# Performance work log

Hardware: AMD Instinct MI355X
Metric: run time of the kernel (lower is better)

Reference implementation:

```python
"""Two-layer hybrid decoder trunk with parallel head groups (Hymba-style) and adaLN conditioning.

Each layer:
  mixer sub-layer : h = RMSNorm(x)*(1+scale)+shift ; p = h @ W_in (one combined projection whose
                    columns are partitioned among three head groups)
                    A: chunked causal spatial gating unit (gMLP), 4 heads x 64
                    B: Griffin recurrent block (causal conv4 + RG-LRU), 6 blocks x 64
                    C: RWKV-7 time mixing (data-dependent decay, generalized delta-rule state), 6 heads x 64
                    y = concat(A,B,C) @ W_out ; x = x + gate * y
  channel sub-layer: h = RMSNorm(x)*(1+scale)+shift ; x = x + gate * ConvGLU-FFN(h)
Final RMSNorm.
Inputs : x (BATCH, SEQ, D_MODEL) f32, c (BATCH, D_MODEL) f32, per-layer weights stacked on a DEPTH axis.
Output : (BATCH, SEQ, D_MODEL).
"""
import jax, jax.numpy as jnp
from jax import lax

D_MODEL = 1024
BATCH = 8
SEQ = 4096
DEPTH = 2

HEAD_DIM = 64
D_A = D_MODEL // 4
D_B = 3 * D_MODEL // 8
D_C = 3 * D_MODEL // 8
D_MIX = D_A + D_B + D_C
N_HEADS_A = D_A // HEAD_DIM
N_BLOCKS_B = D_B // HEAD_DIM
N_HEADS_C = D_C // HEAD_DIM
CHUNK = 128
CONV_B = 4
LRU_C = 8.0
LORA_W = 64
LORA_A = 64
LORA_G = 128
D_FF = 2816
CONV_FF = 3
N_MOD = 6
EPS = 1e-6
LN_EPS = 1e-5
GN_EPS = 64e-5
P_A = 2 * D_A
P_B = 2 * D_B
P_C = 3 * D_C + LORA_W + LORA_A + LORA_G
P_IN = P_A + P_B + P_C


def rms_norm(x, g):
    xf = x.astype(jnp.float32)
    y = xf * lax.rsqrt(jnp.mean(xf * xf, axis=-1, keepdims=True) + EPS)
    return (y * g.astype(jnp.float32)).astype(x.dtype)


def causal_dwconv(x, w, b):
    k_w = w.shape[0]
    s = x.shape[1]
    xp = jnp.pad(x, ((0, 0), (k_w - 1, 0), (0, 0)))
    y = b + w[0] * xp[:, 0:s]
    for j in range(1, k_w):
        y = y + w[j] * xp[:, j:j + s]
    return y


def token_shift(x):
    return jnp.pad(x[:, :-1], ((0, 0), (1, 0), (0, 0)))


def chunked_sgu(p, ln_g, ln_b, w_s, b_s):
    z = jax.nn.gelu(p)
    u, v = jnp.split(z, 2, axis=-1)
    vf = v.astype(jnp.float32)
    mu = jnp.mean(vf, axis=-1, keepdims=True)
    var = jnp.mean(jnp.square(vf - mu), axis=-1, keepdims=True)
    v = ((vf - mu) * lax.rsqrt(var + LN_EPS) * ln_g.astype(jnp.float32) + ln_b.astype(jnp.float32)).astype(p.dtype)
    bn, s, _ = v.shape
    v = v.reshape(bn, s // CHUNK, CHUNK, N_HEADS_A, HEAD_DIM)
    mask = jnp.tril(jnp.ones((CHUNK, CHUNK), dtype=bool))
    w = jnp.where(mask, w_s, 0.0)
    mixed = jnp.einsum('hts,bnshd->bnthd', w, v) + b_s.T[None, None, :, :, None]
    return u * mixed.reshape(bn, s, D_A)


def rg_lru_block(p, conv_w, conv_b, w_ra, b_ra, w_ix, b_ix, lam):
    xr, yg = jnp.split(p, 2, axis=-1)
    xr = causal_dwconv(xr, conv_w, conv_b)
    bn, s, _ = xr.shape
    xh = xr.reshape(bn, s, N_BLOCKS_B, HEAD_DIM)
    r = jax.nn.sigmoid(jnp.einsum('bshi,hij->bshj', xh, w_ra).reshape(bn, s, D_B) + b_ra)
    i = jax.nn.sigmoid(jnp.einsum('bshi,hij->bshj', xh, w_ix).reshape(bn, s, D_B) + b_ix)
    log_a = (-LRU_C * r.astype(jnp.float32)) * jax.nn.softplus(-lam.astype(jnp.float32))
    a = jnp.exp(log_a)
    bterm = jnp.sqrt(-jnp.expm1(2.0 * log_a)) * (i * xr).astype(jnp.float32)

    def combine(left, right):
        a1, b1 = left
        a2, b2 = right
        return a1 * a2, a2 * b1 + b2

    _, h = lax.associative_scan(combine, (a, bterm), axis=1)
    return jax.nn.gelu(yg) * h.astype(p.dtype)


def rwkv7_time_mix(p, mu, w0, w2, a0, a2, g2, k_k, k_a, r_k, ln_w, ln_b):
    p = p + (token_shift(p) - p) * mu
    r, k, v, xw, xa, xg = jnp.split(
        p, [D_C, 2 * D_C, 3 * D_C, 3 * D_C + LORA_W, 3 * D_C + LORA_W + LORA_A], axis=-1)
    w = -jax.nn.softplus(-(w0 + jnp.tanh(xw) @ w2)) - 0.5
    decay = jnp.exp(-jnp.exp(w.astype(jnp.float32)))
    a = jax.nn.sigmoid(a0 + xa @ a2)
    g = jax.nn.sigmoid(xg) @ g2
    bn, s, _ = r.shape

    def heads(t):
        return t.astype(jnp.float32).reshape(bn, s, N_HEADS_C, HEAD_DIM)

    kk = heads(k * k_k)
    kk = kk * lax.rsqrt(jnp.maximum(jnp.sum(kk * kk, axis=-1, keepdims=True), 1e-24))
    k = k * (1.0 + (a - 1.0) * k_a)
    rh, kh, vh, wh, ah = heads(r), heads(k), heads(v), heads(decay), heads(a)

    def step(state, inp):
        r_t, w_t, k_t, v_t, kk_t, a_t = inp
        sa = jnp.einsum('bhvk,bhk->bhv', state, kk_t)
        state = (state * w_t[:, :, None, :]
                 - sa[..., :, None] * (kk_t * a_t)[..., None, :]
                 + v_t[..., :, None] * k_t[..., None, :])
        return state, jnp.einsum('bhvk,bhk->bhv', state, r_t)

    seq_first = [jnp.moveaxis(t, 1, 0) for t in (rh, wh, kh, vh, kk, ah)]
    state0 = jnp.zeros((bn, N_HEADS_C, HEAD_DIM, HEAD_DIM), jnp.float32)
    _, out = lax.scan(step, state0, tuple(seq_first))
    out = jnp.moveaxis(out, 0, 1)
    mean = jnp.mean(out, axis=-1, keepdims=True)
    var = jnp.mean(jnp.square(out - mean), axis=-1, keepdims=True)
    out = ((out - mean) * lax.rsqrt(var + GN_EPS) * ln_w.astype(jnp.float32).reshape(N_HEADS_C, HEAD_DIM)
           + ln_b.astype(jnp.float32).reshape(N_HEADS_C, HEAD_DIM))
    bonus = jnp.sum(rh * kh * r_k.astype(jnp.float32), axis=-1, keepdims=True) * vh
    out = (out + bonus).reshape(bn, s, D_C).astype(p.dtype)
    return out * g


def conv_glu_ffn(h, w_up, conv_w, conv_b, w_down):
    gate, val = jnp.split(h @ w_up, 2, axis=-1)
    gate = causal_dwconv(gate, conv_w, conv_b)
    return (jax.nn.silu(gate) * val) @ w_down


def setup_inputs(seed: int = 0) -> dict:
    key = jax.random.key(seed)
    ks = jax.random.split(key, 40)
    f32 = jnp.float32
    nrm = lambda k, shape, s: jax.random.normal(k, shape, f32) * s
    L = DEPTH
    u_a = jax.random.uniform(ks[15], (L, D_B), f32, 0.9, 0.999)
    s_a = u_a ** (1.0 / LRU_C)
    return {
        "x": nrm(ks[0], (BATCH, SEQ, D_MODEL), 1.0),
        "c": nrm(ks[1], (BATCH, D_MODEL), 1.0),
        "w_mod": nrm(ks[2], (L, D_MODEL, N_MOD * D_MODEL), 0.5 * D_MODEL ** -0.5),
        "b_mod": nrm(ks[3], (L, N_MOD * D_MODEL), 0.02),
        "norm_mix": 1.0 + nrm(ks[4], (L, D_MODEL), 0.02),
        "w_in": nrm(ks[5], (L, D_MODEL, P_IN), D_MODEL ** -0.5),
        "w_out": nrm(ks[6], (L, D_MIX, D_MODEL), D_MIX ** -0.5),
        "sgu_ln_g": 1.0 + nrm(ks[7], (L, D_A), 0.02),
        "sgu_ln_b": nrm(ks[8], (L, D_A), 0.02),
        "sgu_w": nrm(ks[9], (L, N_HEADS_A, CHUNK, CHUNK), 0.05),
        "sgu_b": 1.0 + nrm(ks[10], (L, N_HEADS_A, CHUNK), 0.02),
        "lru_conv_w": nrm(ks[11], (L, CONV_B, D_B), CONV_B ** -0.5),
        "lru_conv_b": nrm(ks[12], (L, D_B), 0.02),
        "lru_w_a": nrm(ks[13], (L, N_BLOCKS_B, HEAD_DIM, HEAD_DIM), HEAD_DIM ** -0.5),
        "lru_b_a": nrm(ks[14], (L, D_B), 0.02),
        "lru_w_x": nrm(ks[16], (L, N_BLOCKS_B, HEAD_DIM, HEAD_DIM), HEAD_DIM ** -0.5),
        "lru_b_x": nrm(ks[17], (L, D_B), 0.02),
        "lru_lambda": jnp.log(s_a) - jnp.log1p(-s_a),
        "rwkv_mu": jax.random.uniform(ks[18], (L, P_C), f32, 0.0, 1.0),
        "rwkv_w0": jax.random.uniform(ks[19], (L, D_C), f32, -6.0, -1.0),
        "rwkv_w2": nrm(ks[20], (L, LORA_W, D_C), 0.5 * LORA_W ** -0.5),
        "rwkv_a0": nrm(ks[21], (L, D_C), 0.1),
        "rwkv_a2": nrm(ks[22], (L, LORA_A, D_C), 0.5 * LORA_A ** -0.5),
        "rwkv_g2": nrm(ks[23], (L, LORA_G, D_C), LORA_G ** -0.5),
        "rwkv_k_k": 0.85 + nrm(ks[24], (L, D_C), 0.02),
        "rwkv_k_a": 1.0 + nrm(ks[25], (L, D_C), 0.02),
        "rwkv_r_k": nrm(ks[26], (L, N_HEADS_C, HEAD_DIM), 0.1),
        "rwkv_ln_w": 1.0 + nrm(ks[27], (L, D_C), 0.02),
        "rwkv_ln_b": nrm(ks[28], (L, D_C), 0.02),
        "norm_ffn": 1.0 + nrm(ks[29], (L, D_MODEL), 0.02),
        "ffn_w_up": nrm(ks[30], (L, D_MODEL, 2 * D_FF), D_MODEL ** -0.5),
        "ffn_conv_w": nrm(ks[31], (L, CONV_FF, D_FF), CONV_FF ** -0.5),
        "ffn_conv_b": nrm(ks[32], (L, D_FF), 0.02),
        "ffn_w_down": nrm(ks[33], (L, D_FF, D_MODEL), D_FF ** -0.5),
        "norm_final": 1.0 + nrm(ks[34], (D_MODEL,), 0.02),
    }


def reference(x, c, w_mod, b_mod, norm_mix, w_in, w_out,
              sgu_ln_g, sgu_ln_b, sgu_w, sgu_b,
              lru_conv_w, lru_conv_b, lru_w_a, lru_b_a, lru_w_x, lru_b_x, lru_lambda,
              rwkv_mu, rwkv_w0, rwkv_w2, rwkv_a0, rwkv_a2, rwkv_g2, rwkv_k_k, rwkv_k_a,
              rwkv_r_k, rwkv_ln_w, rwkv_ln_b,
              norm_ffn, ffn_w_up, ffn_conv_w, ffn_conv_b, ffn_w_down, norm_final):
    c_act = jax.nn.silu(c)
    for l in range(DEPTH):
        mod = c_act @ w_mod[l] + b_mod[l]
        sh1, sc1, gt1, sh2, sc2, gt2 = [m[:, None, :] for m in jnp.split(mod, N_MOD, axis=-1)]
        h = rms_norm(x, norm_mix[l]) * (1.0 + sc1) + sh1
        p = h @ w_in[l]
        p_a, p_b, p_c = jnp.split(p, [P_A, P_A + P_B], axis=-1)
        y_a = chunked_sgu(p_a, sgu_ln_g[l], sgu_ln_b[l], sgu_w[l], sgu_b[l])
        y_b = rg_lru_block(p_b, lru_conv_w[l], lru_conv_b[l], lru_w_a[l], lru_b_a[l],
                           lru_w_x[l], lru_b_x[l], lru_lambda[l])
        y_c = rwkv7_time_mix(p_c, rwkv_mu[l], rwkv_w0[l], rwkv_w2[l], rwkv_a0[l], rwkv_a2[l],
                             rwkv_g2[l], rwkv_k_k[l], rwkv_k_a[l], rwkv_r_k[l],
                             rwkv_ln_w[l], rwkv_ln_b[l])
        y = jnp.concatenate([y_a, y_b, y_c], axis=-1) @ w_out[l]
        x = x + gt1 * y
        h = rms_norm(x, norm_ffn[l]) * (1.0 + sc2) + sh2
        x = x + gt2 * conv_glu_ffn(h, ffn_w_up[l], ffn_conv_w[l], ffn_conv_b[l], ffn_w_down[l])
    return rms_norm(x, norm_final)
```

## Files before the change

kernel.hip:

```cpp
#include <hip/hip_runtime.h>
#include <hip/hip_cooperative_groups.h>
#include <cstdio>
#include <cstdint>
namespace pg8 {
#define PG8_LAS __attribute__((address_space(3)))
typedef unsigned short bf16_t;
typedef short bf16x8 __attribute__((ext_vector_type(8)));
typedef float f32x4 __attribute__((ext_vector_type(4)));
typedef unsigned u32x4 __attribute__((ext_vector_type(4)));
constexpr int BM = 256, BK = 64, HALF = 128, HTB = HALF * BK * 2  , STAGE_BYTES = 8 * HTB, NXCD = 8, WGM = 8;

__host__ __device__ __forceinline__ int lds_byte(int r, int c) { const int st = (r >> 4) * 2 + (c >> 5), rr = r & 15, cc = c & 31, ob = rr * 64 + cc * 2; return st * 1024 + (ob ^ (((ob >> 9) & 1) << 5)); }
__host__ __device__ __forceinline__ void stage_rc(int b, int& R, int& C) { const int st = b / 1024, sb = b % 1024, swz = sb ^ (((sb >> 9) & 1) << 5); R = (st >> 1) * 16 + swz / 64; C = (st & 1) * 32 + (swz % 64) / 2; }
__host__ __device__ __forceinline__ int perm32(int rho) { const int n = rho >> 4, i = rho & 15; return 8 * (i >> 2) + 4 * n + (i & 3); }

struct Unit { int pm, pn; };
struct Gemm { const bf16_t* A; const bf16_t* Bt; int M, N, K; };

struct StaticOrder {
    int nM, nN, nwg, G, c;
    __host__ __device__ void init(int M, int N, int G_, int c_) { nM = M / BM; nN = N / BM; nwg = nM * nN; G = G_; c = c_; }
    __host__ __device__ bool next(int i, Unit& u) const {
        const long L = (long)i * G + c; if (L >= nwg) return false;
        int wgid = (int)L; { const int q = nwg / NXCD, r = nwg % NXCD, xcd = wgid % NXCD, off = wgid / NXCD; wgid = (xcd < r ? xcd * (q + 1) : r * (q + 1) + (xcd - r) * q) + off; }
// ... 28 lines not shown
        for (int bj = 0; bj < 2; ++bj)
#pragma unroll
            for (int n = 0; n < 2; ++n) bv[bj][n] = bias ? *(const f32x4*)(bias + bcol0 + bj * HALF + 4 * n) : (f32x4){0.f, 0.f, 0.f, 0.f};
#pragma unroll
        for (int ai = 0; ai < 2; ++ai)
#pragma unroll
            for (int m = 0; m < 4; ++m) { bf16_t* rowp = base + (size_t)(row0 + ai * HALF + m * 16) * ldc + col0;
#pragma unroll
                for (int bj = 0; bj < 2; ++bj) { f32x4 v0 = acc[ai][bj][m][0] + bv[bj][0], v1 = acc[ai][bj][m][1] + bv[bj][1];
                    if (ACT == 1) { f32x2 a = gelu_pk((f32x2){v0[0], v0[1]}), b = gelu_pk((f32x2){v0[2], v0[3]}), c = gelu_pk((f32x2){v1[0], v1[1]}), d = gelu_pk((f32x2){v1[2], v1[3]});
                        v0 = (f32x4){a.x, a.y, b.x, b.y}; v1 = (f32x4){c.x, c.y, d.x, d.y}; }
                    v0 = v0 * sc; v1 = v1 * sc; u32x4 w; w.x = cvt_pk_bf16(v0[0], v0[1]); w.y = cvt_pk_bf16(v0[2], v0[3]); w.z = cvt_pk_bf16(v1[0], v1[1]); w.w = cvt_pk_bf16(v1[2], v1[3]);
                    *(u32x4*)(rowp + bj * HALF) = w; } }
    }
};

struct EpiRes {
    static constexpr bool PERM = false, AFTER_DRAIN = false;
    const float* base; float* out; int ldc; const float* gate; int gate_ld; int rows_per_batch;
    __device__ __forceinline__ void operator()(const f32x4 (&acc)[2][2][4][2], const Unit& u, int wr, int wc, int fr, int fq) const {
        const int row0 = u.pm * BM + wr * 64 + fr, col0 = u.pn * BM + wc * 32 + 4 * fq;
        const float* gp = gate + (size_t)((u.pm * BM) / rows_per_batch) * gate_ld + col0;
        f32x4 gv[2][2];
#pragma unroll
        for (int bj = 0; bj < 2; ++bj)
#pragma unroll
            for (int n = 0; n < 2; ++n) gv[bj][n] = *(const f32x4*)(gp + bj * HALF + n * 16);
        f32x4 pre[3][2][2];
#define ER_LOAD(slot, g_) do { const size_t off_ = (size_t)(row0 + ((g_) >> 2) * HALF + ((g_) & 3) * 16) * ldc + col0; _Pragma("unroll") for (int bj = 0; bj < 2; ++bj) _Pragma("unroll") for (int n = 0; n < 2; ++n) pre[slot][bj][n] = *(const f32x4*)(base + off_ + bj * HALF + n * 16); } while (0)
        ER_LOAD(0, 0); ER_LOAD(1, 1);
#pragma unroll
        for (int g = 0; g < 8; ++g) { const int ai = g >> 2, m = g & 3; const size_t off = (size_t)(row0 + ai * HALF + m * 16) * ldc + col0;
            if (g + 2 < 8) ER_LOAD((g + 2) % 3, g + 2);
#pragma unroll
            for (int bj = 0; bj < 2; ++bj)
#pragma unroll
                for (int n = 0; n < 2; ++n) *(f32x4*)(out + off + bj * HALF + n * 16) = pre[g % 3][bj][n] + gv[bj][n] * acc[ai][bj][m][n]; }
#undef ER_LOAD
    }
};
struct EpiGV {
    static constexpr bool PERM = true, AFTER_DRAIN = false;
    bf16_t* G; bf16_t* V; int ldc;
    __device__ __forceinline__ void operator()(const f32x4 (&acc)[2][2][4][2], const Unit& u, int wr, int wc, int fr, int fq) const {
        const int row0 = u.pm * BM + wr * 64 + fr, col0 = u.pn * HALF + wc * 32 + 8 * fq;
#pragma unroll
        for (int ai = 0; ai < 2; ++ai)
#pragma unroll
            for (int m = 0; m < 4; ++m) { const size_t off = (size_t)(row0 + ai * HALF + m * 16) * ldc + col0;
#pragma unroll
                for (int bj = 0; bj < 2; ++bj) { const f32x4 v0 = acc[ai][bj][m][0], v1 = acc[ai][bj][m][1];
                    u32x4 w; w.x = cvt_pk_bf16(v0[0], v0[1]); w.y = cvt_pk_bf16(v0[2], v0[3]); w.z = cvt_pk_bf16(v1[0], v1[1]); w.w = cvt_pk_bf16(v1[2], v1[3]);
                    *(u32x4*)((bj ? V : G) + off) = w; } }
    }
};
template <class Epi, class Sched, bool ALIGN_EPI = false, bool SP2 = false>
__device__ __forceinline__ void gemm_phase(PG8_LAS unsigned char* lds, const Gemm g, const Sched& S, const Epi& E) {
    int tid_ = threadIdx.x; asm volatile("" : "+v"(tid_));
    const int tid = tid_, wid = __builtin_amdgcn_readfirstlane(tid >> 6), lane = tid & 63, wr = wid >> 2, wc = wid & 3, fr = lane & 15, fq = lane >> 4;
    const int K = g.K, nt = K / BK;
    unsigned voffA[2], voffB[2];
#pragma unroll
    for (int i = 0; i < 2; ++i) { int R, C; stage_rc(tid * 16 + i * 8192, R, C); const int Rb = Epi::PERM ? ((R & ~31) + perm32(R & 31)) : R;
        voffA[i] = (unsigned)(R * K + C) * 2u; voffB[i] = (unsigned)(Rb * K + C) * 2u; }
    const size_t kstep = (size_t)(BK * 2);
    const size_t hstep = (size_t)HALF * K * 2;
    const size_t tstep = 2 * hstep;
    const unsigned ldsw = (unsigned)wid * 1024u;
    const int aoff = lds_byte(wr * 64 + fr, fq * 8), boff = lds_byte(wc * 32 + fr, fq * 8);
#define PG8_SA(b, h) (((b) * 2 + (h)) * HTB)
#define PG8_SB(b, h) ((4 + (b) * 2 + (h)) * HTB)
#define PG8_STAGE(bufoff, gbase, voff) do { _Pragma("unroll") for (int _i = 0; _i < 2; ++_i) \
        __builtin_amdgcn_global_load_lds((const unsigned*)((const char*)(gbase) + (voff)[_i]), (PG8_LAS unsigned*)(lds + (bufoff) + ldsw + _i * 8192), 16, 0, 0); } while (0)
#define PG8_LDA(dst, b, h) do { _Pragma("unroll") for (int m = 0; m < 4; ++m) _Pragma("unroll") for (int k = 0; k < 2; ++k) dst[m][k] = *(const PG8_LAS bf16x8*)(lds + PG8_SA(b, h) + aoff + m * 2048 + k * 1024); } while (0)
#define PG8_LDB(dst, b, h) do { _Pragma("unroll") for (int n = 0; n < 2; ++n) _Pragma("unroll") for (int k = 0; k < 2; ++k) dst[n][k] = *(const PG8_LAS bf16x8*)(lds + PG8_SB(b, h) + boff + n * 2048 + k * 1024); } while (0)
#define PG8_MMA(ai, bj, At, Bt) do { __builtin_amdgcn_s_setprio(1); _Pragma("unroll") for (int m = 0; m < 4; ++m) _Pragma("unroll") for (int n = 0; n < 2; ++n) _Pragma("unroll") for (int k = 0; k < 2; ++k) \
        acc[ai][bj][m][n] = __builtin_amdgcn_mfma_f32_16x16x32_bf16(Bt[n][k], At[m][k], acc[ai][bj][m][n], 0, 0, 0); __builtin_amdgcn_s_setprio(0); } while (0)
#define PG8_WAIT_V(n) asm volatile("s_waitcnt vmcnt(" #n ")" ::: "memory")
#define PG8_WAIT_L(n) asm volatile("s_waitcnt lgkmcnt(" #n ")" ::: "memory")
#define PG8_BAR __builtin_amdgcn_s_barrier()
#define PG8_SCHED __builtin_amdgcn_sched_barrier(0)
    Unit cur, nxt; int ui = 0;
    if (!S.next(0, cur)) return;
    f32x4 acc[2][2][4][2];
#pragma unroll
    for (int a = 0; a < 2; ++a)
#pragma unroll
        for (int b = 0; b < 2; ++b)
#pragma unroll
            for (int m = 0; m < 4; ++m)
#pragma unroll
                for (int n = 0; n < 2; ++n) acc[a][b][m][n] = (f32x4){0.f, 0.f, 0.f, 0.f};
    bf16x8 At[4][2], B0[2][2], B1[2][2];
    const char* cA = (const char*)g.A + (size_t)cur.pm * tstep; const char* cB = (const char*)g.Bt + (size_t)cur.pn * tstep;
    S.a_ready(cur);
    if constexpr (SP2) {
        PG8_STAGE(PG8_SB(0, 0), cB, voffB); PG8_STAGE(PG8_SB(0, 1), cB + hstep, voffB); PG8_STAGE(PG8_SA(0, 0), cA, voffA); PG8_STAGE(PG8_SA(0, 1), cA + hstep, voffA);
        if (wr == 1) PG8_BAR;
        PG8_WAIT_V(2); PG8_BAR;
        PG8_STAGE(PG8_SB(1, 0), cB + kstep, voffB); PG8_STAGE(PG8_SA(1, 0), cA + kstep, voffA); PG8_STAGE(PG8_SB(1, 1), cB + hstep + kstep, voffB);
        PG8_WAIT_V(6); PG8_BAR;
    } else {
        PG8_STAGE(PG8_SB(0, 0), cB, voffB); PG8_STAGE(PG8_SA(0, 0), cA, voffA); PG8_STAGE(PG8_SB(0, 1), cB + hstep, voffB); PG8_STAGE(PG8_SA(0, 1), cA + hstep, voffA);
        if (wr == 1) PG8_BAR;
        PG8_WAIT_V(4); PG8_BAR;
        PG8_STAGE(PG8_SB(1, 0), cB + kstep, voffB); PG8_STAGE(PG8_SA(1, 0), cA + kstep, voffA); PG8_STAGE(PG8_SB(1, 1), cB + hstep + kstep, voffB);
// ... 45 lines not shown
            for (int b = 0; b < 2; ++b)
#pragma unroll
                for (int m = 0; m < 4; ++m)
#pragma unroll
                    for (int n = 0; n < 2; ++n) acc[a][b][m][n] = (f32x4){0.f, 0.f, 0.f, 0.f};
        cur = nxt; cA = nA; cB = nB; ++ui;
        if constexpr (ALIGN_EPI) { if (wr == 1) PG8_BAR; }
    }
    PG8_WAIT_V(0);
    if constexpr (!ALIGN_EPI) { if (wr == 0) PG8_BAR; }
    PG8_BAR;
    if constexpr (Epi::AFTER_DRAIN) { E.fused(acc, cur, wr, wc, fr, fq, lds, wid, lane); S.done(cur); }
#undef PG8_SA
#undef PG8_SB
#undef PG8_STAGE
#undef PG8_LDA
#undef PG8_LDB
#undef PG8_MMA
#undef PG8_WAIT_V
#undef PG8_WAIT_L
#undef PG8_BAR
#undef PG8_SCHED
}
}

namespace cg = cooperative_groups;
#ifndef MK_MODE
#define MK_MODE 2
#endif
constexpr int NWAVES = 8;

constexpr int NB = 8, SEQ = 4096, DM = 1024, NL = 2;
constexpr int M = NB * SEQ;
constexpr int PIN = 2688, PINP = 2816;
constexpr int DFF = 2816, DUP = 2 * DFF;
constexpr int DA = 256, DB = 384, DC = 384;
constexpr int NMOD = 6 * DM;
constexpr int PC_OFF = 1280;
constexpr int NPHASE = 22;

constexpr size_t MiB = 1u << 20;
constexpr size_t WS_CTL = 0, CTL_ZERO_BYTES = 64 * 1024;
constexpr size_t WS_SMALL = 1 * MiB;
constexpr size_t SM_SGUW = 0, SM_LRUWA = 256 * 1024, SM_LRUWX = 352 * 1024, SM_RW2 = 448 * 1024, SM_RA2 = 544 * 1024, SM_RG2 = 640 * 1024;
constexpr size_t WS_MOD = 2 * MiB;
constexpr size_t WS_LRUS = 3 * MiB;
constexpr size_t WS_WIN = 4 * MiB, WS_WOUT = 15 * MiB, WS_WUP = 19 * MiB, WS_WDN = 41 * MiB;
constexpr size_t WS_HY = 64 * MiB;
constexpr size_t WS_P = 128 * MiB;
constexpr size_t WS_UV = 304 * MiB;
constexpr size_t WS_R = 304 * MiB, WS_K = 328 * MiB, WS_V = 352 * MiB, WS_KK = 376 * MiB, WS_BV = 400 * MiB;
constexpr size_t WS_WD = 424 * MiB;
constexpr size_t WS_Q2 = 472 * MiB;
constexpr size_t WS_END = 512 * MiB;
static_assert(WS_Q2 + (size_t)M * 384 * 2 <= WS_END && WS_UV + (size_t)M * DFF * 2 <= WS_END && WS_P + (size_t)M * PINP * 2 <= WS_UV, "d_ws map");
static_assert(WS_WDN + (size_t)NL * DM * DFF * 2 <= WS_HY && WS_WIN + (size_t)NL * PINP * DM * 2 <= WS_WOUT && WS_WUP + (size_t)NL * DUP * DM * 2 <= WS_WDN, "weights map");
constexpr int CW_BAR = 1024;

constexpr int RING_BYTES = 131072;
constexpr int LDSCTL_OFF = RING_BYTES, MISC_OFF = LDSCTL_OFF + 320;
constexpr int LDS_BYTES = 147456;

#define GAS __attribute__((address_space(1)))
#define LAS __attribute__((address_space(3)))
typedef unsigned short bf16;
typedef float f32x4 __attribute__((ext_vector_type(4)));
typedef float f32x2 __attribute__((ext_vector_type(2)));
typedef float f32x16 __attribute__((ext_vector_type(16)));
typedef short bf16x8 __attribute__((ext_vector_type(8)));
typedef unsigned u32x2 __attribute__((ext_vector_type(2)));
typedef unsigned u32x4 __attribute__((ext_vector_type(4)));
typedef GAS unsigned gu32;
#define RLX_AGENT __ATOMIC_RELAXED, __HIP_MEMORY_SCOPE_AGENT

__device__ __forceinline__ float bflo(unsigned w) { return __builtin_bit_cast(float, w << 16); }
__device__ __forceinline__ float bfhi(unsigned w) { return __builtin_bit_cast(float, w & 0xffff0000u); }
__device__ __forceinline__ float bf1(bf16 u) { return __builtin_bit_cast(float, (unsigned)u << 16); }
__device__ __forceinline__ unsigned pk2(float lo, float hi) { return pg8::cvt_pk_bf16(lo, hi); }
__device__ __forceinline__ bf16 f2bf(float f) { return (bf16)(pg8::cvt_pk_bf16(f, f) & 0xffffu); }
__device__ __forceinline__ f32x4 unpack4(u32x2 w) { return (f32x4){bflo(w.x), bfhi(w.x), bflo(w.y), bfhi(w.y)}; }
__device__ __forceinline__ u32x2 pack4(f32x4 v) { u32x2 w; w.x = pk2(v[0], v[1]); w.y = pk2(v[2], v[3]); return w; }

__device__ __forceinline__ float fexp(float x) { return __builtin_amdgcn_exp2f(x * 1.4426950408889634f); }
__device__ __forceinline__ float flog(float x) { return __builtin_amdgcn_logf(x) * 0.6931471805599453f; }
__device__ __forceinline__ float fsigmoid(float x) { return __builtin_amdgcn_rcpf(1.f + fexp(-x)); }
__device__ __forceinline__ float fgelu(float x) { const float y = 1.5957691216f * x * (1.f + 0.044715f * x * x); return x * fsigmoid(y); }
__device__ __forceinline__ float fsilu(float x) { return x * fsigmoid(x); }
__device__ __forceinline__ float fsoftplus(float x) { return fmaxf(x, 0.f) + flog(1.f + fexp(-fabsf(x))); }
__device__ __forceinline__ float fsoftplus_acc(float x) { return fmaxf(x, 0.f) + log1pf(expf(-fabsf(x))); }
__device__ __forceinline__ float ftanh(float x) { return 1.f - 2.f * __builtin_amdgcn_rcpf(1.f + fexp(2.f * x)); }
__device__ __forceinline__ float fnegexpm1(float x) {
    const float ser = -x * (1.f + x * (0.5f + x * (0.16666667f + x * (0.041666668f + x * (0.008333334f + x * 0.0013888889f)))));
    return x > -0.25f ? ser : 1.f - fexp(x);
}
__device__ __forceinline__ int opaque_tid() { int t = threadIdx.x; asm volatile("" : "+v"(t)); return t; }
template <int CTRL> __device__ __forceinline__ float dppf(float x) { return __builtin_bit_cast(float, __builtin_amdgcn_mov_dpp(__builtin_bit_cast(int, x), CTRL, 0xf, 0xf, true)); }
__device__ __forceinline__ float red16(float p) { p += dppf<0xB1>(p); p += dppf<0x4E>(p); p += dppf<0x141>(p); p += dppf<0x128>(p); return p; }
__device__ __forceinline__ float wave_sum(float v) {
#pragma unroll
    for (int o = 1; o < 64; o <<= 1) v += __shfl_xor(v, o);
    return v;
}
#define XB_TMO      128
#define XB_XCNT(j)  (256  + 64 * (j))
#define XB_XSUB(j)  (1280 + 64 * (j))
#define XB_XGEN(j)  (2304 + 64 * (j))
#define XB_TOP      3328
#define XB_TOPGEN   3392
#define XCD_BAR_WORDS 3456
#define XB_SPIN_CAP (1u << 18)

__device__ __forceinline__ unsigned xb_ld(unsigned* p)              { return __hip_atomic_load(p, __ATOMIC_RELAXED, __HIP_MEMORY_SCOPE_AGENT); }
__device__ __forceinline__ unsigned xb_add(unsigned* p, unsigned v) { return __hip_atomic_fetch_add(p, v, __ATOMIC_RELAXED, __HIP_MEMORY_SCOPE_AGENT); }
// ... 17 lines not shown
    for (;;) {
        sum = 0u; cnt = 0u; mine = 0u;
#pragma unroll
        for (unsigned j = 0; j < 16; ++j) { const unsigned c = xb_ld(&bar[XB_XCNT(j)]); sum += c; cnt += (c > 0u) ? 1u : 0u; mine = (j == x) ? c : mine; }
        if (sum == G) break;
        __builtin_amdgcn_s_sleep(1);
        if ((++sp & 255u) == 0u) { if (xb_ld(&bar[XB_TMO])) break; if (sp > XB_SPIN_CAP) { atomicAdd(&bar[XB_TMO], 1u); break; } }
    }
    nloc = mine > 0u ? mine : 1u; nx = cnt > 0u ? cnt : 1u;
}

__device__ __forceinline__ void xcd_barrier(const XcdBarrier& b) {
    asm volatile("s_waitcnt vmcnt(0)" ::: "memory");
    __syncthreads();
    if (threadIdx.x == 0) {
        unsigned* bar = b.bar;
        __builtin_amdgcn_s_waitcnt(0);
        unsigned nloc = b.st[0], nx = b.st[1];
        if (nloc == 0u) { xcd_barrier_complete(bar, b.x, nloc, nx); b.st[0] = nloc; b.st[1] = nx; }
        const unsigned old = xb_add(&bar[XB_XSUB(b.x)], 1u);
        const unsigned gen = old / nloc;
        if (old + 1u == (gen + 1u) * nloc) {
            __builtin_amdgcn_fence(__ATOMIC_RELEASE, "agent");
            asm volatile("s_waitcnt vmcnt(0)" ::: "memory");
            const unsigned og = xb_add(&bar[XB_TOP], 1u);
            const unsigned tg = og / nx;
            if (og + 1u == (tg + 1u) * nx) xb_add(&bar[XB_TOPGEN], 1u);
            else XB_SPIN(xb_ld(&bar[XB_TOPGEN]) == tg, bar);
            __builtin_amdgcn_fence(__ATOMIC_ACQUIRE, "agent");
            xb_add(&bar[XB_XGEN(b.x)], 1u);
            asm volatile("s_waitcnt vmcnt(0)" ::: "memory");
        } else {
            XB_SPIN(xb_ld(&bar[XB_XGEN(b.x)]) == gen, bar);
            __builtin_amdgcn_fence(__ATOMIC_ACQUIRE, "agent");
            asm volatile("s_waitcnt vmcnt(0)" ::: "memory");
        }
    }
    __syncthreads();
}

struct Frame {
    LAS unsigned char* lds;
    volatile LAS unsigned* MISC;
    gu32* ctl;
    int wave, vcu, G;
    const float *x, *c, *w_mod, *b_mod, *norm_mix, *w_in, *w_out, *sgu_ln_g, *sgu_ln_b, *sgu_w, *sgu_b, *lru_conv_w, *lru_conv_b, *lru_w_a, *lru_b_a, *lru_w_x, *lru_b_x, *lru_lambda,
        *rwkv_mu, *rwkv_w0, *rwkv_w2, *rwkv_a0, *rwkv_a2, *rwkv_g2, *rwkv_k_k, *rwkv_k_a, *rwkv_r_k, *rwkv_ln_w, *rwkv_ln_b, *norm_ffn, *ffn_w_up, *ffn_conv_w, *ffn_conv_b, *ffn_w_down, *norm_final;
    float* out;
    bf16 *SGUW, *LRUWA, *LRUWX, *RW2, *RA2, *RG2;
    float *MOD, *LRUSA, *LRUSH;
    bf16 *WIN, *WOUT, *WUP, *WDN;
    bf16 *HY, *P, *UG, *UV, *R, *K, *V, *KK, *BV, *Q2;
    float *O, *WD;
};

__device__ __forceinline__ void p0_transpose_item(const float* W, int K, int N, bf16* WT, int k0, int n0, int drow0, LAS float* scr, int lane) {
#pragma unroll 8
    for (int i = 0; i < 32; ++i) { const int kk = 2 * i + (lane >> 5); scr[kk * 33 + (lane & 31)] = W[(size_t)(k0 + kk) * N + n0 + (lane & 31)]; }
    asm volatile("s_waitcnt lgkmcnt(0)" ::: "memory");
    const int c = lane & 7;
#pragma unroll
    for (int j = 0; j < 4; ++j) { const int n = (lane >> 3) + 8 * j; const LAS float* s = scr + (8 * c) * 33 + n;
        u32x4 o; o.x = pk2(s[0 * 33], s[1 * 33]); o.y = pk2(s[2 * 33], s[3 * 33]); o.z = pk2(s[4 * 33], s[5 * 33]); o.w = pk2(s[6 * 33], s[7 * 33]);
        *(u32x4*)(WT + (size_t)(drow0 + n) * K + k0 + 8 * c) = o; }
    asm volatile("s_waitcnt lgkmcnt(0)" ::: "memory");
}
__device__ __forceinline__ void p0_prologue(Frame& F) {
    const int tid = opaque_tid(), lane = tid & 63, wave = F.wave;
    const int gw = F.vcu * NWAVES + wave, NGW = F.G * NWAVES;
    const int gt = F.vcu * (NWAVES * 64) + tid, NGT = F.G * NWAVES * 64;
    if (F.vcu < 192) {
        LAS float* cact = (LAS float*)(F.lds + 73728);
        LAS float* red = (LAS float*)(F.lds + 106496);
        for (int i = tid; i < NB * DM; i += NWAVES * 64) { const float cv = F.c[i]; cact[i] = cv * fsigmoid(cv); }
        __syncthreads();
        const int l = F.vcu / 96, n0 = (F.vcu % 96) * 64;
        const float* wm = F.w_mod + ((size_t)l * DM + 128 * wave) * NMOD + n0 + lane;
        float acc[NB];
#pragma unroll
        for (int b = 0; b < NB; ++b) acc[b] = 0.f;
        for (int k4 = 0; k4 < 128; k4 += 4) {
            const float w0 = wm[(size_t)(k4 + 0) * NMOD], w1 = wm[(size_t)(k4 + 1) * NMOD], w2 = wm[(size_t)(k4 + 2) * NMOD], w3 = wm[(size_t)(k4 + 3) * NMOD];
#pragma unroll
            for (int b = 0; b < NB; ++b) { const f32x4 cv = *(const LAS f32x4*)(cact + b * DM + 128 * wave + k4); acc[b] += cv[0] * w0 + cv[1] * w1 + cv[2] * w2 + cv[3] * w3; }
        }
#pragma unroll
        for (int b = 0; b < NB; ++b) red[(wave * NB + b) * 64 + lane] = acc[b];
        __syncthreads();
        { const int b = tid >> 6, col = tid & 63; float s = F.b_mod[l * NMOD + n0 + col];
#pragma unroll
          for (int w = 0; w < NWAVES; ++w) s += red[(w * NB + b) * 64 + col];
          F.MOD[(size_t)(l * NB + b) * NMOD + n0 + col] = s; }
        __syncthreads();
    }
    {
        LAS float* scr = (LAS float*)(F.lds + wave * 9216);
        constexpr int I_IN = (DM / 64) * (PIN / 32), I_OUT = (DM / 64) * (DM / 32), I_UP = (DM / 64) * (DUP / 32), I_DN = (DFF / 64) * (DM / 32);
        constexpr int PER_L = I_IN + I_OUT + I_UP + I_DN;
        for (int it = gw; it < NL * PER_L; it += NGW) {
            const int l = it / PER_L; int r = it % PER_L;
            if (r < I_IN) { const int nblk = PIN / 32, kb = r / nblk, nb = r % nblk; p0_transpose_item(F.w_in + (size_t)l * DM * PIN, DM, PIN, F.WIN + (size_t)l * PINP * DM, 64 * kb, 32 * nb, 32 * nb, scr, lane); continue; } r -= I_IN;
            if (r < I_OUT) { const int nblk = DM / 32, kb = r / nblk, nb = r % nblk; p0_transpose_item(F.w_out + (size_t)l * DM * DM, DM, DM, F.WOUT + (size_t)l * DM * DM, 64 * kb, 32 * nb, 32 * nb, scr, lane); continue; } r -= I_OUT;
            if (r < I_UP) { const int nblk = DUP / 32, kb = r / nblk, nb = r % nblk; const int n0 = 32 * nb, isv = n0 >= DFF ? 1 : 0, j = n0 - isv * DFF, drow = (j / 128) * 256 + isv * 128 + (j % 128);
                p0_transpose_item(F.ffn_w_up + (size_t)l * DM * DUP, DM, DUP, F.WUP + (size_t)l * DUP * DM, 64 * kb, n0, drow, scr, lane); continue; } r -= I_UP;
            { const int nblk = DM / 32, kb = r / nblk, nb = r % nblk; p0_transpose_item(F.ffn_w_down + (size_t)l * DFF * DM, DFF, DM, F.WDN + (size_t)l * DM * DFF, 64 * kb, 32 * nb, 32 * nb, scr, lane); }
        }
// ... 389 lines not shown
        const int idx = idx0 + it * stride;
        if (it + 1 < NIT) { if (it & 1) FIN_LOAD(fin[0], idx + stride); else FIN_LOAD(fin[1], idx + stride); }
        const FinIn& T = (it & 1) ? fin[1] : fin[0];
        const int m = idx / 6, h = idx - 6 * m; const int n4 = 64 * h + 4 * q;
        const f32x4 ov = T.ov;
        const float mean = red16((ov[0] + ov[1]) + (ov[2] + ov[3])) * (1.f / 64.f);
        const f32x4 d = ov - mean;
        const float var = red16((d[0] * d[0] + d[1] * d[1]) + (d[2] * d[2] + d[3] * d[3])) * (1.f / 64.f);
        const float rstd = __builtin_amdgcn_rsqf(var + 64e-5f);
        const f32x4 lw = *(const f32x4*)(F.rwkv_ln_w + l * DC + n4), lb = *(const f32x4*)(F.rwkv_ln_b + l * DC + n4), rk = *(const f32x4*)(F.rwkv_r_k + l * DC + n4);
        const f32x4 r4 = unpack4(T.r), k4 = unpack4(T.k), v4 = unpack4(T.v);
        const f32x4 t4 = r4 * k4 * rk;
        const float bs = red16((t4[0] + t4[1]) + (t4[2] + t4[3]));
        const f32x4 g4 = unpack4(T.g);
        const f32x4 y = ((d * rstd) * lw + lb + v4 * bs) * g4;
        *(u32x2*)(Y + (size_t)m * DM + 640 + n4) = pack4(y);
    }
#undef FIN_LOAD
}
__device__ __forceinline__ void ffn_glu_phase(Frame& F, const int l) {
    constexpr int CG = DFF / 8, SEG = 32, NSEG = M / SEG;
    const int gt = F.vcu * (NWAVES * 64) + opaque_tid(), NGT = F.G * NWAVES * 64;
    for (int id = gt; id < NSEG * CG; id += NGT) {
        const int rsg = id / CG, cg8 = id - rsg * CG; const int col = 8 * cg8; const size_t row0 = (size_t)rsg * SEG;
        float w0[8], w1[8], w2[8], cb[8], x1[8], x2[8];
        { const float* cw = F.ffn_conv_w + (size_t)l * 3 * DFF + col; const float* cbp = F.ffn_conv_b + (size_t)l * DFF + col;
#pragma unroll
          for (int e = 0; e < 8; ++e) { w0[e] = cw[e]; w1[e] = cw[DFF + e]; w2[e] = cw[2 * DFF + e]; cb[e] = cbp[e]; x1[e] = 0.f; x2[e] = 0.f; } }
        if ((row0 & (SEQ - 1)) != 0) {
            const u32x4 a = *(const u32x4*)(F.UG + (row0 - 2) * DFF + col), bq = *(const u32x4*)(F.UG + (row0 - 1) * DFF + col);
            x2[0] = bflo(a.x); x2[1] = bfhi(a.x); x2[2] = bflo(a.y); x2[3] = bfhi(a.y); x2[4] = bflo(a.z); x2[5] = bfhi(a.z); x2[6] = bflo(a.w); x2[7] = bfhi(a.w);
            x1[0] = bflo(bq.x); x1[1] = bfhi(bq.x); x1[2] = bflo(bq.y); x1[3] = bfhi(bq.y); x1[4] = bflo(bq.z); x1[5] = bfhi(bq.z); x1[6] = bflo(bq.w); x1[7] = bfhi(bq.w);
        }
        u32x4 ga[4], va[4], gb[4], vb[4];
#define FF_LOAD(G_, V_, grp) do { _Pragma("unroll") for (int i_ = 0; i_ < 4; ++i_) { G_[i_] = *(const u32x4*)(F.UG + (row0 + 4 * (grp) + i_) * DFF + col); V_[i_] = *(const u32x4*)(F.UV + (row0 + 4 * (grp) + i_) * DFF + col); } } while (0)
#define FF_DO(G_, V_, grp) do { _Pragma("unroll") for (int i_ = 0; i_ < 4; ++i_) { const u32x4 gq = G_[i_], vq = V_[i_]; float x0[8], vv[8], y[8]; \
            x0[0] = bflo(gq.x); x0[1] = bfhi(gq.x); x0[2] = bflo(gq.y); x0[3] = bfhi(gq.y); x0[4] = bflo(gq.z); x0[5] = bfhi(gq.z); x0[6] = bflo(gq.w); x0[7] = bfhi(gq.w); \
            vv[0] = bflo(vq.x); vv[1] = bfhi(vq.x); vv[2] = bflo(vq.y); vv[3] = bfhi(vq.y); vv[4] = bflo(vq.z); vv[5] = bfhi(vq.z); vv[6] = bflo(vq.w); vv[7] = bfhi(vq.w); \
            _Pragma("unroll") for (int e = 0; e < 8; ++e) { const float gc = cb[e] + w0[e] * x2[e] + w1[e] * x1[e] + w2[e] * x0[e]; y[e] = fsilu(gc) * vv[e]; x2[e] = x1[e]; x1[e] = x0[e]; } \
            u32x4 o; o.x = pk2(y[0], y[1]); o.y = pk2(y[2], y[3]); o.z = pk2(y[4], y[5]); o.w = pk2(y[6], y[7]); \
            *(u32x4*)(F.UV + (row0 + 4 * (grp) + i_) * DFF + col) = o; } } while (0)
        FF_LOAD(ga, va, 0);
        for (int grp = 0; grp < SEG / 4; grp += 2) {
            FF_LOAD(gb, vb, grp + 1);
            FF_DO(ga, va, grp);
            if (grp + 2 < SEG / 4) FF_LOAD(ga, va, grp + 2);
            FF_DO(gb, vb, grp + 1);
        }
#undef FF_LOAD
#undef FF_DO
    }
}

struct Args { const float* in[35]; float* out; unsigned char* ws; int ph_lo, ph_hi; };
__device__ __forceinline__ void frame_init(Frame& F, LAS unsigned char* lds) {
    typedef const __attribute__((address_space(4))) Args* ArgP;
    ArgP ap = (ArgP)__builtin_amdgcn_kernarg_segment_ptr(); asm volatile("" : "+s"(ap));
    F.lds = lds; F.MISC = (volatile LAS unsigned*)(lds + MISC_OFF);
    F.wave = __builtin_amdgcn_readfirstlane(threadIdx.x >> 6);
    F.G = gridDim.x; { const int bx = blockIdx.x; F.vcu = (F.G % 8 == 0) ? (bx % 8) * (F.G / 8) + bx / 8 : bx; }
    unsigned char* ws = ap->ws;
    F.ctl = (gu32*)(ws + WS_CTL);
    F.x = ap->in[0]; F.c = ap->in[1]; F.w_mod = ap->in[2]; F.b_mod = ap->in[3]; F.norm_mix = ap->in[4]; F.w_in = ap->in[5]; F.w_out = ap->in[6];
    F.sgu_ln_g = ap->in[7]; F.sgu_ln_b = ap->in[8]; F.sgu_w = ap->in[9]; F.sgu_b = ap->in[10];
    F.lru_conv_w = ap->in[11]; F.lru_conv_b = ap->in[12]; F.lru_w_a = ap->in[13]; F.lru_b_a = ap->in[14]; F.lru_w_x = ap->in[15]; F.lru_b_x = ap->in[16]; F.lru_lambda = ap->in[17];
    F.rwkv_mu = ap->in[18]; F.rwkv_w0 = ap->in[19]; F.rwkv_w2 = ap->in[20]; F.rwkv_a0 = ap->in[21]; F.rwkv_a2 = ap->in[22]; F.rwkv_g2 = ap->in[23]; F.rwkv_k_k = ap->in[24]; F.rwkv_k_a = ap->in[25];
    F.rwkv_r_k = ap->in[26]; F.rwkv_ln_w = ap->in[27]; F.rwkv_ln_b = ap->in[28]; F.norm_ffn = ap->in[29]; F.ffn_w_up = ap->in[30]; F.ffn_conv_w = ap->in[31]; F.ffn_conv_b = ap->in[32];
    F.ffn_w_down = ap->in[33]; F.norm_final = ap->in[34]; F.out = ap->out;
    F.SGUW = (bf16*)(ws + WS_SMALL + SM_SGUW); F.LRUWA = (bf16*)(ws + WS_SMALL + SM_LRUWA); F.LRUWX = (bf16*)(ws + WS_SMALL + SM_LRUWX);
    F.RW2 = (bf16*)(ws + WS_SMALL + SM_RW2); F.RA2 = (bf16*)(ws + WS_SMALL + SM_RA2); F.RG2 = (bf16*)(ws + WS_SMALL + SM_RG2);
    F.MOD = (float*)(ws + WS_MOD); F.LRUSA = (float*)(ws + WS_LRUS); F.LRUSH = F.LRUSA + 256 * DB;
    F.WIN = (bf16*)(ws + WS_WIN); F.WOUT = (bf16*)(ws + WS_WOUT); F.WUP = (bf16*)(ws + WS_WUP); F.WDN = (bf16*)(ws + WS_WDN);
    F.HY = (bf16*)(ws + WS_HY); F.P = (bf16*)(ws + WS_P); F.UG = (bf16*)(ws + WS_P); F.UV = (bf16*)(ws + WS_UV); F.O = (float*)(ws + WS_P);
    F.R = (bf16*)(ws + WS_R); F.K = (bf16*)(ws + WS_K); F.V = (bf16*)(ws + WS_V); F.KK = (bf16*)(ws + WS_KK); F.BV = (bf16*)(ws + WS_BV); F.WD = (float*)(ws + WS_WD); F.Q2 = (bf16*)(ws + WS_Q2);
}
__global__ void __launch_bounds__(NWAVES * 64, 2) mk_fwd(Args args) {
    extern __shared__ __attribute__((aligned(16))) unsigned char lds_raw[];
    LAS unsigned char* const lds = (LAS unsigned char*)lds_raw;
    for (int u = threadIdx.x; u < (LDS_BYTES - LDSCTL_OFF) / 4; u += NWAVES * 64) ((LAS unsigned*)(lds + LDSCTL_OFF))[u] = 0u;
    __syncthreads();
#if MK_MODE == 2
    XcdBarrier bar = xcd_barrier_post((unsigned*)((gu32*)(args.ws + WS_CTL) + CW_BAR), (volatile LAS unsigned*)(lds + MISC_OFF) + 8);
#define GRID_BAR() xcd_barrier(bar)
#elif MK_MODE == 1
    cg::grid_group grid = cg::this_grid();
#define GRID_BAR() grid.sync()
#else
#define GRID_BAR() do { } while (0)
#endif
    const int lo = args.ph_lo, hi = args.ph_hi;
#define IN(k) (lo <= (k) && (k) < hi)
#ifndef MK_PHMASK
#define MK_PHMASK 0xFFF
#endif
#define EN(t) (((MK_PHMASK) >> (t)) & 1)
#ifndef MK_DUPMASK
#define MK_DUPMASK 0
#endif
#define REP2(t) (((MK_DUPMASK) >> (t)) & 1)
#define SEAM(k) do { if (IN(k) && IN((k) + 1)) GRID_BAR(); } while (0)
#define PH_BEGIN(t, k) if (EN(t) && IN(k)) { for (int rep = 0; rep <= REP2(t); ++rep) { if (rep) GRID_BAR(); Frame F; frame_init(F, lds); \
        const float* mod_l = F.MOD + (size_t)l * NB * NMOD; const float* Xin = (l == 0) ? F.x : F.out; (void)mod_l; (void)Xin;
#define PH_END(k) } } SEAM(k);

    { const int l = 0; PH_BEGIN(0, 0) p0_prologue(F); PH_END(0) }
    for (int l = 0; l < NL; ++l) {
        const int pb = 1 + 10 * l;
        PH_BEGIN(1, pb + 0) norm_mod_phase(F, Xin, F.norm_mix + l * DM, mod_l, 0, 1, F.HY); PH_END(pb + 0)
        PH_BEGIN(2, pb + 1) pg8::Gemm g{F.HY, F.WIN + (size_t)l * PINP * DM, M, PINP, DM}; pg8::StaticOrder S; S.init(M, PINP, F.G, (int)blockIdx.x);
            pg8::EpiBf16<0> E{F.P, PINP, nullptr, 0, 0, 1.f};
            pg8::gemm_phase<pg8::EpiBf16<0>, pg8::StaticOrder, true, true>(F.lds, g, S, E); PH_END(pb + 1)
        PH_BEGIN(3, pb + 2) for (int ch = F.vcu; ch < M / 128; ch += F.G) mix_chunk(F, l, ch); PH_END(pb + 2)
        PH_BEGIN(4, pb + 3)
            if (F.G >= 256) { if (F.vcu < 192) rwkv_scan_item(F, F.vcu); else if (rep == 0) for (int ch = F.vcu - 192; ch < M / 128; ch += F.G - 192) lru_fin_chunk(F, ch); }
            else { for (int it = F.vcu; it < 192; it += F.G) { rwkv_scan_item(F, it); __syncthreads(); } if (rep == 0) for (int ch = F.vcu; ch < M / 128; ch += F.G) lru_fin_chunk(F, ch); }
        PH_END(pb + 3)
        PH_BEGIN(5, pb + 4) rwkv_fin_phase(F, l); PH_END(pb + 4)
        PH_BEGIN(6, pb + 5) pg8::Gemm g{F.HY, F.WOUT + (size_t)l * DM * DM, M, DM, DM}; pg8::StaticOrder S; S.init(M, DM, F.G, (int)blockIdx.x);
            pg8::EpiRes E{Xin, (REP2(6) && rep == 0) ? (float*)F.P : F.out, DM, mod_l + 2 * DM, NMOD, SEQ};
            pg8::gemm_phase<pg8::EpiRes, pg8::StaticOrder, true, true>(F.lds, g, S, E); PH_END(pb + 5)
        PH_BEGIN(7, pb + 6) norm_mod_phase(F, F.out, F.norm_ffn + l * DM, mod_l, 3, 4, F.HY); PH_END(pb + 6)
        PH_BEGIN(8, pb + 7) pg8::Gemm g{F.HY, F.WUP + (size_t)l * DUP * DM, M, DUP, DM}; pg8::StaticOrder S; S.init(M, DUP, F.G, (int)blockIdx.x);
            pg8::EpiGV E{F.UG, F.UV, DFF};
            pg8::gemm_phase<pg8::EpiGV, pg8::StaticOrder, true, true>(F.lds, g, S, E); PH_END(pb + 7)
        PH_BEGIN(9, pb + 8) ffn_glu_phase(F, l); PH_END(pb + 8)
        PH_BEGIN(10, pb + 9) pg8::Gemm g{F.UV, F.WDN + (size_t)l * DM * DFF, M, DM, DFF}; pg8::StaticOrder S; S.init(M, DM, F.G, (int)blockIdx.x);
            pg8::EpiRes E{F.out, (REP2(10) && rep == 0) ? (float*)F.P : F.out, DM, mod_l + 5 * DM, NMOD, SEQ};
            pg8::gemm_phase<pg8::EpiRes, pg8::StaticOrder, true, true>(F.lds, g, S, E); PH_END(pb + 9)
    }
    { const int l = 0; PH_BEGIN(11, NPHASE - 1) final_norm_phase(F, F.out, F.norm_final); PH_END(NPHASE - 1) }
#undef IN
#undef SEAM
}

extern "C" void kernel_launch(void* const* d_in, const int* in_sizes, int n_in, void* d_out, int out_size, void* d_ws, size_t ws_size, hipStream_t stream) {
    static int grid = 0;
    if (grid == 0) {
        if (n_in != 35 || in_sizes[0] != M * DM || out_size != M * DM || ws_size < WS_END) { fprintf(stderr, "kernel_launch: unexpected shapes (n_in %d, in0 %d, out %d, ws %zu); nothing launched\n", n_in, n_in > 0 ? in_sizes[0] : -1, out_size, ws_size); grid = -1; return; }
        int dev = 0, cus = 0, per_cu = 0;
        if (hipGetDevice(&dev) != hipSuccess || hipDeviceGetAttribute(&cus, hipDeviceAttributeMultiprocessorCount, dev) != hipSuccess) { grid = -1; return; }
        if (hipFuncSetAttribute((const void*)mk_fwd, hipFuncAttributeMaxDynamicSharedMemorySize, LDS_BYTES) != hipSuccess) { fprintf(stderr, "kernel_launch: hipFuncSetAttribute failed\n"); grid = -1; return; }
        if (hipOccupancyMaxActiveBlocksPerMultiprocessor(&per_cu, (const void*)mk_fwd, NWAVES * 64, LDS_BYTES) != hipSuccess || per_cu < 1) { fprintf(stderr, "kernel_launch: occupancy query says %d blocks per CU\n", per_cu); per_cu = 1; }
        (void)hipGetLastError();
        grid = cus;
    }
    if (grid < 0) return;
    Args a{};
    for (int i = 0; i < 35; ++i) a.in[i] = (const float*)d_in[i];
    a.out = (float*)d_out; a.ws = (unsigned char*)d_ws;
#if MK_MODE == 0
    for (int ph = 0; ph < NPHASE; ++ph) { a.ph_lo = ph; a.ph_hi = ph + 1; hipLaunchKernelGGL(mk_fwd, dim3(grid), dim3(NWAVES * 64), LDS_BYTES, stream, a); }
#else
    (void)hipMemsetAsync((char*)d_ws + WS_CTL, 0, CTL_ZERO_BYTES, stream);
    a.ph_lo = 0; a.ph_hi = NPHASE;
#if MK_MODE == 1
    void* kargs[] = {&a};
    hipError_t e = hipLaunchCooperativeKernel((const void*)mk_fwd, dim3(grid), dim3(NWAVES * 64), kargs, LDS_BYTES, stream);
    if (e != hipSuccess) fprintf(stderr, "kernel_launch: cooperative launch failed: %s (grid %d)\n", hipGetErrorString(e), grid);
#else
    hipLaunchKernelGGL(mk_fwd, dim3(grid), dim3(NWAVES * 64), LDS_BYTES, stream, a);
#endif
#endif
}
```

Baseline: 3.470 ms.

## Fuse causal conv and SiLU-GLU into FFN up-projection GEMM epilogue

The FFN up-projection GEMM epilogue now applies the 3-tap causal depthwise conv, SiLU gating and multiply by the value half directly, writing the bf16 hidden activation. Neighbouring rows come from DPP lane shifts inside a wave and from an LDS tail exchange across waves. Each tile's boundary rows are spilled to global scratch (TG/HG/HV), and a small fix-up phase recomputes the first two rows of each 256-row tile. This removes the full write and re-read of the gate/value intermediates and the separate GLU pass over M x DFF, at the cost of extra epilogue work, a barrier, and a boundary fix-up phase.

```diff
diff --git a/kernel.hip b/kernel.hip
--- a/kernel.hip
+++ b/kernel.hip
@@ -104,6 +104,65 @@
                 for (int bj = 0; bj < 2; ++bj) { const f32x4 v0 = acc[ai][bj][m][0], v1 = acc[ai][bj][m][1];
                     u32x4 w; w.x = cvt_pk_bf16(v0[0], v0[1]); w.y = cvt_pk_bf16(v0[2], v0[3]); w.z = cvt_pk_bf16(v1[0], v1[1]); w.w = cvt_pk_bf16(v1[2], v1[3]);
                     *(u32x4*)((bj ? V : G) + off) = w; } }
+    }
+};
+
+template <int CTRL> __device__ __forceinline__ float dpp_keep(float old, float src) {
+    return __builtin_bit_cast(float, __builtin_amdgcn_update_dpp(__builtin_bit_cast(int, old), __builtin_bit_cast(int, src), CTRL, 0xf, 0xf, false)); }
+template <int CTRL> __device__ __forceinline__ float dpp_mov(float src) { return __builtin_bit_cast(float, __builtin_amdgcn_mov_dpp(__builtin_bit_cast(int, src), CTRL, 0xf, 0xf, true)); }
+struct EpiGLU {
+    static constexpr bool PERM = true, AFTER_DRAIN = false;
+    bf16_t* H; int ldc; const float* cw; const float* cb; float* TG; float* HG; float* HV; PG8_LAS float* tail;
+    __device__ __forceinline__ void operator()(const f32x4 (&acc)[2][2][4][2], const Unit& u, int wr, int wc, int fr, int fq) const {
+        const int row0 = u.pm * BM + wr * 64 + fr, cl = wc * 32 + 8 * fq, col0 = u.pn * HALF + cl;
+        if (fr >= 14) {
+#pragma unroll
+            for (int ai = 0; ai < 2; ++ai)
+#pragma unroll
+                for (int n = 0; n < 2; ++n) *(PG8_LAS f32x4*)(tail + ((ai * 2 + wr) * 2 + (fr - 14)) * 128 + cl + 4 * n) = acc[ai][0][3][n];
+            if (wr == 1) {
+#pragma unroll
+                for (int n = 0; n < 2; ++n) *(f32x4*)(TG + ((size_t)u.pm * 2 + (fr - 14)) * ldc + col0 + 4 * n) = acc[1][0][3][n];
+            }
+        }
+        if (wr == 0 && fr < 2) {
+#pragma unroll
+            for (int n = 0; n < 2; ++n) { *(f32x4*)(HG + ((size_t)u.pm * 2 + fr) * ldc + col0 + 4 * n) = acc[0][0][0][n]; *(f32x4*)(HV + ((size_t)u.pm * 2 + fr) * ldc + col0 + 4 * n) = acc[0][1][0][n]; }
+        }
+        f32x4 w0[2], w1[2], w2[2], b0[2];
+#pragma unroll
+        for (int n = 0; n < 2; ++n) { w0[n] = *(const f32x4*)(cw + col0 + 4 * n); w1[n] = *(const f32x4*)(cw + ldc + col0 + 4 * n); w2[n] = *(const f32x4*)(cw + 2 * ldc + col0 + 4 * n); b0[n] = *(const f32x4*)(cb + col0 + 4 * n); }
+        asm volatile("s_waitcnt lgkmcnt(0)" ::: "memory"); __builtin_amdgcn_s_barrier(); asm volatile("" ::: "memory");
+#pragma unroll
+        for (int ai = 0; ai < 2; ++ai) {
+            f32x4 t0[2], t1[2];
+            const bool have = (wr == 1) || (ai == 1);
+            const int sa = (wr == 1) ? ai : 0, sw = (wr == 1) ? 0 : 1;
+#pragma unroll
+            for (int n = 0; n < 2; ++n) {
+                t0[n] = have ? *(const PG8_LAS f32x4*)(tail + ((sa * 2 + sw) * 2 + 0) * 128 + cl + 4 * n) : (f32x4){0.f, 0.f, 0.f, 0.f};
+                t1[n] = have ? *(const PG8_LAS f32x4*)(tail + ((sa * 2 + sw) * 2 + 1) * 128 + cl + 4 * n) : (f32x4){0.f, 0.f, 0.f, 0.f}; }
+#pragma unroll
+            for (int m = 0; m < 4; ++m) {
+                u32x4 wout;
+#pragma unroll
+                for (int n = 0; n < 2; ++n) {
+                    f32x4 hv;
+#pragma unroll
+                    for (int i = 0; i < 4; ++i) {
+                        const float g0 = acc[ai][0][m][n][i];
+                        float p1, p2;
+                        if (m == 0) { p1 = t1[n][i]; p2 = (fr == 0) ? t0[n][i] : t1[n][i]; }
+                        else { const float pv = acc[ai][0][m - 1][n][i]; p1 = dpp_mov<0x121>(pv); p2 = dpp_mov<0x122>(pv); }
+                        const float g1 = dpp_keep<0x111>(p1, g0), g2 = dpp_keep<0x112>(p2, g0);
+                        const float gc = b0[n][i] + w0[n][i] * g2 + w1[n][i] * g1 + w2[n][i] * g0;
+                        hv[i] = gc * __builtin_amdgcn_rcpf(1.f + __builtin_amdgcn_exp2f(-1.4426950408889634f * gc)) * acc[ai][1][m][n][i];
+                    }
+                    if (n == 0) { wout.x = cvt_pk_bf16(hv[0], hv[1]); wout.y = cvt_pk_bf16(hv[2], hv[3]); } else { wout.z = cvt_pk_bf16(hv[0], hv[1]); wout.w = cvt_pk_bf16(hv[2], hv[3]); }
+                }
+                *(u32x4*)(H + (size_t)(row0 + ai * HALF + m * 16) * ldc + col0) = wout;
+            }
+        }
     }
 };
 template <class Epi, class Sched, bool ALIGN_EPI = false, bool SP2 = false>
@@ -255,6 +314,7 @@
 constexpr size_t WS_R = 304 * MiB, WS_K = 328 * MiB, WS_V = 352 * MiB, WS_KK = 376 * MiB, WS_BV = 400 * MiB;
 constexpr size_t WS_WD = 424 * MiB;
 constexpr size_t WS_Q2 = 472 * MiB;
+constexpr size_t WS_TG = 496 * MiB, WS_HG = 500 * MiB, WS_HV = 504 * MiB;
 constexpr size_t WS_END = 512 * MiB;
 static_assert(WS_Q2 + (size_t)M * 384 * 2 <= WS_END && WS_UV + (size_t)M * DFF * 2 <= WS_END && WS_P + (size_t)M * PINP * 2 <= WS_UV, "d_ws map");
 static_assert(WS_WDN + (size_t)NL * DM * DFF * 2 <= WS_HY && WS_WIN + (size_t)NL * PINP * DM * 2 <= WS_WOUT && WS_WUP + (size_t)NL * DUP * DM * 2 <= WS_WDN, "weights map");
@@ -262,6 +322,7 @@
 
 constexpr int RING_BYTES = 131072;
 constexpr int LDSCTL_OFF = RING_BYTES, MISC_OFF = LDSCTL_OFF + 320;
+constexpr int TAIL_OFF = 132096;
 constexpr int LDS_BYTES = 147456;
 
 #define GAS __attribute__((address_space(1)))
@@ -385,6 +446,7 @@
     bf16 *WIN, *WOUT, *WUP, *WDN;
     bf16 *HY, *P, *UG, *UV, *R, *K, *V, *KK, *BV, *Q2;
     float *O, *WD;
+    float *TG, *HG, *HV;
 };
 
 __device__ __forceinline__ void p0_transpose_item(const float* W, int K, int N, bf16* WT, int k0, int n0, int drow0, LAS float* scr, int lane) {
@@ -880,6 +942,25 @@
     }
 }
 
+__device__ __forceinline__ void ffn_fix_phase(Frame& F, const int l) {
+    const int gt = F.vcu * (NWAVES * 64) + opaque_tid(), NGT = F.G * NWAVES * 64;
+    constexpr int C4 = DFF / 4, NT = M / 256;
+    const float* cw = F.ffn_conv_w + (size_t)l * 3 * DFF; const float* cbp = F.ffn_conv_b + (size_t)l * DFF;
+    for (int id = gt; id < NT * C4; id += NGT) {
+        const int pm = id / C4, c = 4 * (id - pm * C4);
+        if ((pm & 15) == 0) continue;
+        const f32x4 w0 = *(const f32x4*)(cw + c), w1 = *(const f32x4*)(cw + DFF + c), w2 = *(const f32x4*)(cw + 2 * DFF + c), cb = *(const f32x4*)(cbp + c);
+        const f32x4 gm2 = *(const f32x4*)(F.TG + ((size_t)(pm - 1) * 2 + 0) * DFF + c), gm1 = *(const f32x4*)(F.TG + ((size_t)(pm - 1) * 2 + 1) * DFF + c);
+        const f32x4 g0 = *(const f32x4*)(F.HG + ((size_t)pm * 2 + 0) * DFF + c), g1 = *(const f32x4*)(F.HG + ((size_t)pm * 2 + 1) * DFF + c);
+        const f32x4 v0 = *(const f32x4*)(F.HV + ((size_t)pm * 2 + 0) * DFF + c), v1 = *(const f32x4*)(F.HV + ((size_t)pm * 2 + 1) * DFF + c);
+        f32x4 h0, h1;
+#pragma unroll
+        for (int e = 0; e < 4; ++e) { const float a = cb[e] + w0[e] * gm2[e] + w1[e] * gm1[e] + w2[e] * g0[e], b = cb[e] + w0[e] * gm1[e] + w1[e] * g0[e] + w2[e] * g1[e];
+            h0[e] = fsilu(a) * v0[e]; h1[e] = fsilu(b) * v1[e]; }
+        *(u32x2*)(F.UV + ((size_t)pm * 256 + 0) * DFF + c) = pack4(h0); *(u32x2*)(F.UV + ((size_t)pm * 256 + 1) * DFF + c) = pack4(h1);
+    }
+}
+
 struct Args { const float* in[35]; float* out; unsigned char* ws; int ph_lo, ph_hi; };
 __device__ __forceinline__ void frame_init(Frame& F, LAS unsigned char* lds) {
     typedef const __attribute__((address_space(4))) Args* ArgP;
@@ -901,6 +982,7 @@
     F.WIN = (bf16*)(ws + WS_WIN); F.WOUT = (bf16*)(ws + WS_WOUT); F.WUP = (bf16*)(ws + WS_WUP); F.WDN = (bf16*)(ws + WS_WDN);
     F.HY = (bf16*)(ws + WS_HY); F.P = (bf16*)(ws + WS_P); F.UG = (bf16*)(ws + WS_P); F.UV = (bf16*)(ws + WS_UV); F.O = (float*)(ws + WS_P);
     F.R = (bf16*)(ws + WS_R); F.K = (bf16*)(ws + WS_K); F.V = (bf16*)(ws + WS_V); F.KK = (bf16*)(ws + WS_KK); F.BV = (bf16*)(ws + WS_BV); F.WD = (float*)(ws + WS_WD); F.Q2 = (bf16*)(ws + WS_Q2);
+    F.TG = (float*)(ws + WS_TG); F.HG = (float*)(ws + WS_HG); F.HV = (float*)(ws + WS_HV);
 }
 __global__ void __launch_bounds__(NWAVES * 64, 2) mk_fwd(Args args) {
     extern __shared__ __attribute__((aligned(16))) unsigned char lds_raw[];
@@ -949,9 +1031,9 @@
             pg8::gemm_phase<pg8::EpiRes, pg8::StaticOrder, true, true>(F.lds, g, S, E); PH_END(pb + 5)
         PH_BEGIN(7, pb + 6) norm_mod_phase(F, F.out, F.norm_ffn + l * DM, mod_l, 3, 4, F.HY); PH_END(pb + 6)
         PH_BEGIN(8, pb + 7) pg8::Gemm g{F.HY, F.WUP + (size_t)l * DUP * DM, M, DUP, DM}; pg8::StaticOrder S; S.init(M, DUP, F.G, (int)blockIdx.x);
-            pg8::EpiGV E{F.UG, F.UV, DFF};
-            pg8::gemm_phase<pg8::EpiGV, pg8::StaticOrder, true, true>(F.lds, g, S, E); PH_END(pb + 7)
-        PH_BEGIN(9, pb + 8) ffn_glu_phase(F, l); PH_END(pb + 8)
+            pg8::EpiGLU E{F.UV, DFF, F.ffn_conv_w + (size_t)l * 3 * DFF, F.ffn_conv_b + (size_t)l * DFF, F.TG, F.HG, F.HV, (LAS float*)(F.lds + TAIL_OFF)};
+            pg8::gemm_phase<pg8::EpiGLU, pg8::StaticOrder, true, true>(F.lds, g, S, E); PH_END(pb + 7)
+        PH_BEGIN(9, pb + 8) ffn_fix_phase(F, l); PH_END(pb + 8)
         PH_BEGIN(10, pb + 9) pg8::Gemm g{F.UV, F.WDN + (size_t)l * DM * DFF, M, DM, DFF}; pg8::StaticOrder S; S.init(M, DM, F.G, (int)blockIdx.x);
             pg8::EpiRes E{F.out, (REP2(10) && rep == 0) ? (float*)F.P : F.out, DM, mod_l + 5 * DM, NMOD, SEQ};
             pg8::gemm_phase<pg8::EpiRes, pg8::StaticOrder, true, true>(F.lds, g, S, E); PH_END(pb + 9)
```

Result: faster. 3.222 ms (-7.1%).
